# Optimization experiments

Hardware: AMD Instinct MI355X
Metric: run time of the kernel (lower is better)

Reference implementation:

```python
import math
import jax, jax.numpy as jnp
from jax import lax
import numpy as np


D_MODEL = 1024
BATCH = 2
SEQ = 8192
DEPTH = 4

GRID_W = 64
CTX_LEN = 256
EPS = 1e-6

DN_H = 4
DN_DK = 128
DN_DV = 128
SHORT_CONV = 3
GLA_H = 4
GLA_DK = 64
GLA_DV = 128
GLA_RANK = 16
GLA_TAU = 16.0
CHUNK = 64
REC_SIZES = (DN_H * DN_DK, DN_H * DN_DK, DN_H * DN_DV, DN_H * DN_DV, 2 * DN_H, 2 * DN_H,
             GLA_H * GLA_DK, GLA_H * GLA_DK, GLA_H * GLA_DV, GLA_H * GLA_DV, 2 * GLA_RANK)
REC_IN = sum(REC_SIZES)
REC_MIX = DN_H * DN_DV + GLA_H * GLA_DV

ATT_H = 8
ATT_KVH = 2
ATT_G = ATT_H // ATT_KVH
ATT_HD = 128
ATT_QKV = (ATT_H + 2 * ATT_KVH) * ATT_HD
Q_BLOCK = 128
ROPE_THETA = 10000.0
ROPE_PAIRS = ATT_HD // 4

D_FF = 2816
FFN_CONV = 3


def _rms(x):
    xf = x.astype(jnp.float32)
    return (xf * lax.rsqrt(jnp.mean(xf * xf, axis=-1, keepdims=True) + EPS)).astype(x.dtype)


def _l2n(x):
    return x * lax.rsqrt(jnp.sum(x * x, axis=-1, keepdims=True) + EPS)


def _modulate(h, shift, scale):
    return h * (1.0 + scale) + shift


def _ada(cond, w, b):
    m = (jax.nn.silu(cond) @ w + b)[:, None, :]
    return jnp.split(m, 6, axis=-1)


def _dwconv(x, w):
    K = w.shape[0]
    p = K // 2
    T = x.shape[1]
    xp = jnp.pad(x, ((0, 0), (p, p), (0, 0)))
    out = xp[:, 0:T] * w[0]
    for i in range(1, K):
        out = out + xp[:, i:i + T] * w[i]
    return out


def _heads(a, n_heads):
    B, T, _ = a.shape
    return jnp.swapaxes(a.reshape(B, T, n_heads, -1), 1, 2)


def _tokens(a):
    B, H, T, hd = a.shape
    return jnp.swapaxes(a, 1, 2).reshape(B, T, H * hd)


def _identity(a):
    return a


def _reverse(a):
    return jnp.flip(a, axis=2)


def _delta_chunked(q, k, v, g, beta, s0):
    B, H, T, _ = q.shape
    dv = v.shape[-1]
    n = T // CHUNK
    q, k, v = (a.reshape(B, H, n, CHUNK, a.shape[-1]) for a in (q, k, v))
    g, beta = (a.reshape(B, H, n, CHUNK) for a in (g, beta))
    G = jnp.cumsum(g, axis=-1)
    incl = jnp.tril(jnp.ones((CHUNK, CHUNK), bool))
    decay = jnp.exp(jnp.where(incl, G[..., :, None] - G[..., None, :], -jnp.inf))
    kb = k * beta[..., None]
    A = jnp.tril(jnp.einsum('bhnid,bhnjd->bhnij', kb, k) * decay, -1)
    eye = jnp.eye(CHUNK, dtype=q.dtype)
    tinv = lax.linalg.triangular_solve(eye + A, jnp.broadcast_to(eye, A.shape),
                                       left_side=True, lower=True, unit_diagonal=True)
    u = tinv @ (v * beta[..., None])
    w = tinv @ (kb * jnp.exp(G)[..., None])
    intra = jnp.einsum('bhnid,bhnjd->bhnij', q, k) * decay
    q_dec = q * jnp.exp(G)[..., None]
    k_dec = k * jnp.exp(G[..., -1:] - G)[..., None]
    g_last = jnp.exp(G[..., -1])

    def step(S, xs):
        qd, kd, w_c, u_c, a_c, gl = xs
        v_new = u_c - w_c @ S
        o = qd @ S + a_c @ v_new
        return S * gl[..., None, None] + jnp.swapaxes(kd, -1, -2) @ v_new, o

    xs = tuple(jnp.moveaxis(a, 2, 0) for a in (q_dec, k_dec, w, u, intra, g_last))
    S, o = lax.scan(step, s0, xs)
    return jnp.moveaxis(o, 0, 2).reshape(B, H, T, dv), S


def _gla_chunked(q, k, v, log_a, s0):
    B, H, T, _ = q.shape
    dv = v.shape[-1]
    n = T // CHUNK
    q, k, v, log_a = (a.reshape(B, H, n, CHUNK, a.shape[-1]) for a in (q, k, v, log_a))
    b = jnp.cumsum(log_a, axis=3)
    b_mid = b[:, :, :, CHUNK // 2:CHUNK // 2 + 1]
    att = jnp.tril(jnp.einsum('bhnid,bhnjd->bhnij', q * jnp.exp(b - b_mid), k * jnp.exp(b_mid - b)))
    o_intra = att @ v
    q_inter = q * jnp.exp(b)
    k_state = k * jnp.exp(b[..., -1:, :] - b)
    a_last = jnp.exp(b[..., -1, :])

    def step(S, xs):
        qd, kd, vc, al = xs
        o = qd @ S
        return S * al[..., :, None] + jnp.swapaxes(kd, -1, -2) @ vc, o

    xs = tuple(jnp.moveaxis(a, 2, 0) for a in (q_inter, k_state, v, a_last))
    S, o_inter = lax.scan(step, s0, xs)
    o = o_intra + jnp.moveaxis(o_inter, 0, 2)
    return o.reshape(B, H, T, dv), S


def _bidir_scan(scan_fn, shared_c, dir_c, shared_l, dir_l, state_shape):
    out_c = 0.0
    out_l = 0.0
    for d in range(2):
        f = _identity if d == 0 else _reverse
        args_c = [f(a) for a in shared_c] + [f(a[d]) for a in dir_c]
        args_l = [f(a) for a in shared_l] + [f(a[d]) for a in dir_l]
        o_c, s_c = scan_fn(*args_c, jnp.zeros(state_shape, jnp.float32))
        o_l, _ = scan_fn(*args_l, s_c)
        out_c = out_c + f(o_c)
        out_l = out_l + f(o_l)
    return out_c, out_l


def _recurrent_mixer(h_c, h_l, w_in, conv_w, a_log, dt_bias, dn_norm, gla_w2, gla_b2, gla_norm, w_out):
    offs = np.cumsum(REC_SIZES)[:-1].tolist()
    f32 = jnp.float32

    def prep(h):
        B, T, _ = h.shape
        dq, dk, dv, dz, da, db, gq, gk, gv, gr, gg = jnp.split(h @ w_in, offs, axis=-1)
        qkv = jax.nn.silu(_dwconv(jnp.concatenate([dq, dk, dv], axis=-1), conv_w)).astype(f32)
        dq, dk, dv = jnp.split(qkv, [DN_H * DN_DK, 2 * DN_H * DN_DK], axis=-1)
        dq = _l2n(_heads(dq, DN_H)) * DN_DK ** -0.5
        dk = _l2n(_heads(dk, DN_H))
        dv = _heads(dv, DN_H)
        g = -jnp.exp(a_log) * jax.nn.softplus(da.astype(f32).reshape(B, T, 2, DN_H) + dt_bias)
        beta = jax.nn.sigmoid(db.astype(f32).reshape(B, T, 2, DN_H))
        g = jnp.transpose(g, (2, 0, 3, 1))
        beta = jnp.transpose(beta, (2, 0, 3, 1))
        gq = _heads(gq.astype(f32), GLA_H) * GLA_DK ** -0.5
        gk = _heads(gk.astype(f32), GLA_H)
        gv = _heads(gv.astype(f32), GLA_H)
        la = jnp.einsum('btdr,drk->dbtk', gg.astype(f32).reshape(B, T, 2, GLA_RANK), gla_w2) + gla_b2[:, None, None, :]
        la = jax.nn.log_sigmoid(la) / GLA_TAU
        la = jnp.transpose(la.reshape(2, B, T, GLA_H, GLA_DK), (0, 1, 3, 2, 4))
        return (dq, dk, dv), (g, beta), (gq, gk, gv), (la,), _heads(dz, DN_H), _heads(gr, GLA_H)

    dn_sc, dn_dc, gla_sc, gla_dc, z_c, r_c = prep(h_c)
    dn_sl, dn_dl, gla_sl, gla_dl, z_l, r_l = prep(h_l)
    B = h_l.shape[0]
    dn_c, dn_l = _bidir_scan(_delta_chunked, dn_sc, dn_dc, dn_sl, dn_dl, (B, DN_H, DN_DK, DN_DV))
    gla_c, gla_l = _bidir_scan(_gla_chunked, gla_sc, gla_dc, gla_sl, gla_dl, (B, GLA_H, GLA_DK, GLA_DV))

    def merge(dn, gla, z, r, dtype):
        dn = _rms(dn) * dn_norm * jax.nn.silu(z)
        gla = _rms(gla) * gla_norm * jax.nn.silu(r)
        return jnp.concatenate([_tokens(dn), _tokens(gla)], axis=-1).astype(dtype) @ w_out

    return merge(dn_c, gla_c, z_c, r_c, h_c.dtype), merge(dn_l, gla_l, z_l, r_l, h_l.dtype)


def _rope_half(x, ang):
    x1, x2 = jnp.split(x.astype(jnp.float32), 2, axis=-1)
    cos = jnp.cos(ang)[:, None, :]
    sin = jnp.sin(ang)[:, None, :]
    return jnp.concatenate([x1 * cos - x2 * sin, x1 * sin + x2 * cos], axis=-1)


def _rope2d(x, ang_row, ang_col):
    xr, xc = jnp.split(x, 2, axis=-1)
    return jnp.concatenate([_rope_half(xr, ang_row), _rope_half(xc, ang_col)], axis=-1).astype(x.dtype)


def _attend(q, k, v):
    s = jnp.einsum('bqkgd,bskd->bkgqs', q.astype(jnp.float32), k.astype(jnp.float32)) * ATT_HD ** -0.5
    p = jax.nn.softmax(s, axis=-1)
    return jnp.einsum('bkgqs,bskd->bqkgd', p.astype(v.dtype), v)


def _attention_mixer(h_c, h_l, w_qkv, q_norm, k_norm, w_out, ang_row, ang_col, need_ctx):
    def prep(h, rotary):
        B, T, _ = h.shape
        q, k, v = jnp.split(h @ w_qkv, [ATT_H * ATT_HD, (ATT_H + ATT_KVH) * ATT_HD], axis=-1)
        q = _rms(q.reshape(B, T, ATT_H, ATT_HD)) * q_norm
        k = _rms(k.reshape(B, T, ATT_KVH, ATT_HD)) * k_norm
        if rotary:
            q = _rope2d(q, ang_row, ang_col)
            k = _rope2d(k, ang_row, ang_col)
        return q.reshape(B, T, ATT_KVH, ATT_G, ATT_HD), k, v.reshape(B, T, ATT_KVH, ATT_HD)

    qc, kc, vc = prep(h_c, False)
    ql, kl, vl = prep(h_l, True)
    keys = jnp.concatenate([kc, kl], axis=1)
    vals = jnp.concatenate([vc, vl], axis=1)
    B, T, _ = h_l.shape
    nb = T // Q_BLOCK
    qb = jnp.moveaxis(ql.reshape(B, nb, Q_BLOCK, ATT_KVH, ATT_G, ATT_HD), 1, 0)
    ol = lax.map(lambda qblk: _attend(qblk, keys, vals), qb)
    ol = jnp.moveaxis(ol, 0, 1).reshape(B, T, ATT_H * ATT_HD) @ w_out
    if need_ctx:
        oc = _attend(qc, kc, vc).reshape(B, h_c.shape[1], ATT_H * ATT_HD) @ w_out
    else:
        oc = None
    return oc, ol


def _conv_ffn(h, w_up, conv_w, w_down):
    gate, val = jnp.split(h @ w_up, 2, axis=-1)
    gate = _dwconv(gate, conv_w)
    return (jax.nn.silu(gate) * val) @ w_down


def setup_inputs(seed: int = 0) -> dict:
    key = jax.random.key(seed)
    ks = iter(jax.random.split(key, 32))
    f32 = jnp.float32

    def nrm(shape, scale):
        return jax.random.normal(next(ks), shape, f32) * scale

    def gain(shape):
        return 1.0 + nrm(shape, 0.02)

    NE = (DEPTH + 1) // 2
    NO = DEPTH // 2
    dt = jnp.exp(jax.random.uniform(next(ks), (NE, 2, DN_H), f32, math.log(1e-3), math.log(1e-1)))
    return {
        'x': nrm((BATCH, SEQ, D_MODEL), 1.0),
        'c': nrm((BATCH, D_MODEL), 1.0),
        'ctx': nrm((BATCH, CTX_LEN, D_MODEL), 1.0),
        'c_ctx': nrm((D_MODEL,), 1.0),
        'mod_w': nrm((DEPTH, D_MODEL, 6 * D_MODEL), 0.5 * D_MODEL ** -0.5),
        'mod_b': nrm((DEPTH, 6 * D_MODEL), 0.02),
        'rec_w_in': nrm((NE, D_MODEL, REC_IN), D_MODEL ** -0.5),
        'rec_conv': nrm((NE, SHORT_CONV, 2 * DN_H * DN_DK + DN_H * DN_DV), 0.5),
        'dn_a_log': jnp.log(jax.random.uniform(next(ks), (NE, 2, DN_H), f32, 1.0, 16.0)),
        'dn_dt_bias': dt + jnp.log(-jnp.expm1(-dt)),
        'dn_norm': gain((NE, DN_DV)),
        'gla_w2': nrm((NE, 2, GLA_RANK, GLA_H * GLA_DK), GLA_RANK ** -0.5),
        'gla_b2': nrm((NE, 2, GLA_H * GLA_DK), 0.1),
        'gla_norm': gain((NE, GLA_DV)),
        'rec_w_out': nrm((NE, REC_MIX, D_MODEL), REC_MIX ** -0.5),
        'att_w_qkv': nrm((NO, D_MODEL, ATT_QKV), D_MODEL ** -0.5),
        'att_q_norm': gain((NO, ATT_HD)),
        'att_k_norm': gain((NO, ATT_HD)),
        'att_w_out': nrm((NO, ATT_H * ATT_HD, D_MODEL), (ATT_H * ATT_HD) ** -0.5),
        'ffn_w_up': nrm((DEPTH, D_MODEL, 2 * D_FF), D_MODEL ** -0.5),
        'ffn_conv': nrm((DEPTH, FFN_CONV, D_FF), 0.5),
        'ffn_w_down': nrm((DEPTH, D_FF, D_MODEL), D_FF ** -0.5),
        'final_norm': gain((D_MODEL,)),
    }


def reference(x, c, ctx, c_ctx, mod_w, mod_b, rec_w_in, rec_conv, dn_a_log, dn_dt_bias, dn_norm,
              gla_w2, gla_b2, gla_norm, rec_w_out, att_w_qkv, att_q_norm, att_k_norm, att_w_out,
              ffn_w_up, ffn_conv, ffn_w_down, final_norm):
# ... rest of the reference not shown
```

## Files before the change

kernel.hip:

```cpp
#include <hip/hip_runtime.h>
#include <hip/hip_cooperative_groups.h>
#include <cstdio>
#include <cstdint>
namespace cg = cooperative_groups;

#ifndef MK_COOP
#define MK_COOP 1
#endif

typedef unsigned short bf16_t;
typedef short bf16x8 __attribute__((ext_vector_type(8)));
typedef short s16x4 __attribute__((ext_vector_type(4)));
typedef float f32x16 __attribute__((ext_vector_type(16)));
typedef float f32x8 __attribute__((ext_vector_type(8)));
typedef float f32x4 __attribute__((ext_vector_type(4)));
typedef unsigned u32x4 __attribute__((ext_vector_type(4)));
#define DI __device__ __forceinline__
#define LBAR() do { asm volatile("s_waitcnt lgkmcnt(0)" ::: "memory"); __builtin_amdgcn_s_barrier(); asm volatile("" ::: "memory"); } while (0)
#define MFMA32(a, b, c) __builtin_amdgcn_mfma_f32_32x32x16_bf16((a), (b), (c), 0, 0, 0)

constexpr int DM = 1024, TB = 8448, CTXL = 256, LAT = 8192, MROWS = 2 * TB;
constexpr int NCH = 132;
constexpr int DFF = 2816;
constexpr int NREC = 3840;
constexpr float EPSF = 1e-6f;

constexpr size_t AL(size_t x) { return (x + 255) / 256 * 256; }
constexpr size_t OFF_XRES = 0;
constexpr size_t OFF_HBF = OFF_XRES + AL((size_t)MROWS * DM * 4);
constexpr size_t OFF_WC = OFF_HBF + AL((size_t)MROWS * DM * 2);
constexpr size_t WC_W2 = (size_t)5632 * 1024 * 2;
constexpr size_t OFF_MODS = OFF_WC + AL(WC_W2 + (size_t)1024 * 2816 * 2);
constexpr size_t OFF_SM = OFF_MODS + AL((size_t)4 * 3 * 6144 * 4);
constexpr size_t OFF_GB = OFF_SM + AL((size_t)MROWS * 64 * 4);
constexpr size_t OFF_SC = OFF_GB + AL((size_t)MROWS * 16 * 4);
constexpr size_t OFF_GL = OFF_SC + AL((size_t)16 * NCH * 64 * 2 * 4);
constexpr size_t OFF_D = OFF_GL + AL((size_t)16 * NCH * 4);
constexpr size_t D_P1 = 0;
constexpr size_t D_W = 0;
constexpr size_t D_INTRA = D_W + (size_t)16 * NCH * 64 * 128 * 2;
constexpr size_t D_P2 = D_P1 + (size_t)MROWS * 1536 * 2;
constexpr size_t D_QQ = D_P2 + (size_t)MROWS * 2048 * 2;
constexpr size_t D_QK = D_QQ + (size_t)MROWS * 512 * 2;
constexpr size_t D_QV = D_QK + (size_t)MROWS * 512 * 2;
constexpr size_t D_DNO = D_QK;
constexpr size_t D_KT = D_QV + (size_t)MROWS * 512 * 2;
constexpr size_t D_GLAO = D_KT + (size_t)MROWS * 512 * 2;
constexpr size_t D_END_E = D_GLAO + (size_t)2 * MROWS * 512 * 2;
constexpr size_t D_END_F = (size_t)MROWS * 5632 * 2;
constexpr size_t OFF_B16_1 = OFF_D + (D_END_E > D_END_F ? D_END_E : D_END_F);
constexpr size_t B16_BYTES = (size_t)8 * NCH * 64 * 64 * 2;
constexpr size_t OFF_BAR = OFF_B16_1 + AL(B16_BYTES);
constexpr size_t WS_NEED = OFF_BAR + 3456 * 4;
constexpr int LDS_BYTES = 132 * 1024;

struct P {
  const float *x, *c, *ctx, *c_ctx, *mod_w, *mod_b, *rec_w_in, *rec_conv, *dn_a_log, *dn_dt_bias, *dn_norm, *gla_w2, *gla_b2, *gla_norm,
      *rec_w_out, *att_w_qkv, *att_q_norm, *att_k_norm, *att_w_out, *ffn_w_up, *ffn_conv, *ffn_w_down, *final_norm;
  float* out;
  char* ws;
};

DI int TIDX() { int t = threadIdx.x; asm volatile("" : "+v"(t)); return t; }
DI int BIDX() { int t = blockIdx.x; asm volatile("" : "+s"(t)); return t; }
DI int GDIM() { int t = gridDim.x; asm volatile("" : "+s"(t)); return t; }
DI float bf2f(bf16_t v) { return __uint_as_float(((unsigned)v) << 16); }
DI bf16_t f2bf(float x) { unsigned u = __float_as_uint(x); u += 0x7fffu + ((u >> 16) & 1u); return (bf16_t)(u >> 16); }
DI unsigned cvtpk(float lo, float hi) { unsigned r; asm volatile("v_cvt_pk_bf16_f32 %0, %1, %2" : "=v"(r) : "v"(lo), "v"(hi)); return r; }
DI int crow(int r, int hi) { return (r & 3) + 8 * (r >> 2) + 4 * hi; }
DI float siluf(float x) { return x / (1.f + expf(-x)); }
DI float sigmf(float x) { return 1.f / (1.f + expf(-x)); }
DI float softplusf(float x) { return fmaxf(x, 0.f) + log1pf(expf(-fabsf(x))); }
DI float wave_sum(float v) {
#pragma unroll
  for (int o = 32; o > 0; o >>= 1) v += __shfl_xor(v, o);
  return v;
}
DI int modrow_of(int R) { const int b = R >= TB ? 1 : 0; const int pp = R - b * TB; return pp < CTXL ? 2 : b; }
template <int KS>
DI f32x16 mma_rows(const bf16_t* arow, const bf16_t* brow, f32x16 acc) {
#pragma unroll
  for (int ks = 0; ks < KS; ++ks) {
    const bf16x8 a = *reinterpret_cast<const bf16x8*>(arow + ks * 16);
    const bf16x8 b = *reinterpret_cast<const bf16x8*>(brow + ks * 16);
    acc = MFMA32(a, b, acc);
  }
// ... 62 lines not shown
    __syncthreads();
}

__device__ __forceinline__ void ph_init(const P& p, char* lds) {
  const int tid = TIDX();
  float* sc = (float*)lds;
  float* red = sc + 3072;
  for (int i = tid; i < 3072; i += 512) { const int r = i >> 10, k = i & 1023; const float v = r < 2 ? p.c[r * 1024 + k] : p.c_ctx[k]; sc[i] = siluf(v); }
  __syncthreads();
  float* mods = (float*)(p.ws + OFF_MODS);
  for (int job = BIDX(); job < 192; job += GDIM()) {
    const int col = job * 128 + (tid & 127), kq = tid >> 7;
    const int L = col / 6144, cl = col - L * 6144;
    const float* w = p.mod_w + ((size_t)L * 1024 + kq * 256) * 6144 + cl;
    float a0 = 0.f, a1 = 0.f, a2 = 0.f;
#pragma unroll 8
    for (int k = 0; k < 256; ++k) { const float wv = w[(size_t)k * 6144]; const int kk = kq * 256 + k; a0 += sc[kk] * wv; a1 += sc[1024 + kk] * wv; a2 += sc[2048 + kk] * wv; }
    red[(kq * 3 + 0) * 128 + (tid & 127)] = a0; red[(kq * 3 + 1) * 128 + (tid & 127)] = a1; red[(kq * 3 + 2) * 128 + (tid & 127)] = a2;
    __syncthreads();
    if (tid < 384) { const int r = tid >> 7, cc = tid & 127; const int c2 = job * 128 + cc; const int L2 = c2 / 6144, cl2 = c2 - L2 * 6144;
      const float s = red[(0 * 3 + r) * 128 + cc] + red[(1 * 3 + r) * 128 + cc] + red[(2 * 3 + r) * 128 + cc] + red[(3 * 3 + r) * 128 + cc] + p.mod_b[L2 * 6144 + cl2];
      mods[((size_t)L2 * 3 + r) * 6144 + cl2] = s; }
    __syncthreads();
  }
  f32x4* xr = (f32x4*)(p.ws + OFF_XRES);
  for (size_t i = (size_t)BIDX() * 512 + tid; i < (size_t)MROWS * 256; i += (size_t)GDIM() * 512) {
    const int R = (int)(i >> 8), c4 = (int)(i & 255); const int b = R >= TB ? 1 : 0, pp = R - b * TB;
    const float* src = pp < CTXL ? p.ctx + ((size_t)b * CTXL + pp) * 1024 : p.x + ((size_t)b * LAT + (pp - CTXL)) * 1024;
    xr[i] = *(const f32x4*)(src + c4 * 4);
  }
}

DI int rec_src_col(int n) { if (n < 2048) return n; if (n < 3584) return n + 16; if (n < 3600) return 2048 + (n - 3584); if (n < 3632) return n; return -1; }
__device__ __forceinline__ void cvt_weight(const float* __restrict__ W, bf16_t* __restrict__ Wt, int K, int Nsrc, int Npad, bool perm) {
  const size_t items = (size_t)Npad * (K >> 3);
  for (size_t it = (size_t)BIDX() * 512 + TIDX(); it < items; it += (size_t)GDIM() * 512) {
    const int n = (int)(it % Npad), kb = (int)(it / Npad);
    const int s = perm ? rec_src_col(n) : n;
    float v[8];
#pragma unroll
    for (int j = 0; j < 8; ++j) v[j] = s >= 0 ? W[(size_t)(kb * 8 + j) * Nsrc + s] : 0.f;
    u32x4 w = {cvtpk(v[0], v[1]), cvtpk(v[2], v[3]), cvtpk(v[4], v[5]), cvtpk(v[6], v[7])};
    *(u32x4*)(Wt + (size_t)n * K + kb * 8) = w;
  }
}

__device__ __forceinline__ void ph_norm(const P& p, int L, int which) {
  const int tid = TIDX(), wid = tid >> 6, lane = tid & 63;
  const float* xr = (const float*)(p.ws + OFF_XRES);
  bf16_t* hb = (bf16_t*)(p.ws + OFF_HBF);
  const float* mods = (const float*)(p.ws + OFF_MODS) + (size_t)L * 3 * 6144;
  for (int R = BIDX() * 8 + wid; R < MROWS; R += GDIM() * 8) {
    const float* row = xr + (size_t)R * 1024;
    f32x4 v[4]; float ss = 0.f;
#pragma unroll
    for (int i = 0; i < 4; ++i) { v[i] = *(const f32x4*)(row + i * 256 + lane * 4); ss += v[i][0] * v[i][0] + v[i][1] * v[i][1] + v[i][2] * v[i][2] + v[i][3] * v[i][3]; }
    ss = wave_sum(ss);
    const float rs = rsqrtf(ss * (1.f / 1024.f) + EPSF);
    const float* mr = mods + (size_t)modrow_of(R) * 6144 + which * 3072;
#pragma unroll
    for (int i = 0; i < 4; ++i) { const int c0 = i * 256 + lane * 4; const f32x4 sh = *(const f32x4*)(mr + c0), scl = *(const f32x4*)(mr + 1024 + c0);
      float o[4];
#pragma unroll
      for (int j = 0; j < 4; ++j) o[j] = v[i][j] * rs * (1.f + scl[j]) + sh[j];
      uint2 w; w.x = cvtpk(o[0], o[1]); w.y = cvtpk(o[2], o[3]);
      *(uint2*)(hb + (size_t)R * 1024 + c0) = w; }
  }
}

struct EpiRec { bf16_t* P1; bf16_t* P2; float* SM;
  DI void operator()(int row, int col, float v) const {
    if (col < 1536) P1[(size_t)row * 1536 + col] = f2bf(v);
    else if (col < 3584) P2[(size_t)row * 2048 + (col - 1536)] = f2bf(v);
    else { const int lc = col - 3584; if (lc < 48) SM[(size_t)row * 64 + lc] = v; } } };
struct EpiBf { bf16_t* O; int ldc;
  DI void operator()(int row, int col, float v) const { O[(size_t)row * ldc + col] = f2bf(v); } };
struct EpiRes { float* X; const float* gate;
  DI void operator()(int row, int col, float v) const { float* q = X + (size_t)row * 1024 + col; *q = *q + gate[(size_t)modrow_of(row) * 6144 + col] * v; } };

template <class Epi>
__device__ __forceinline__ void gemm_phase(char* lds, const bf16_t* __restrict__ A, int lda, const bf16_t* __restrict__ Bt, int K, int nN, const Epi epi, bool skipctx = false) {
  const int tid = TIDX(), wid = tid >> 6, lane = tid & 63, r32 = lane & 31, hi = lane >> 5;
  const int wm = wid >> 1, wn = wid & 1;
  const int nk = K >> 6;
  constexpr int RS = 144, ASZ = 256 * RS, BSZ = 128 * RS, STG = ASZ + BSZ;
  const int ntiles = (skipctx ? 64 : MROWS / 256) * nN;
  const int srow = tid >> 3, spc = tid & 7;
  for (int t = BIDX(); t < ntiles; t += GDIM()) {
    int pm = t / nN; const int pn = t - pm * nN; if (skipctx) pm = pm + 1 + (pm >= 32 ? 1 : 0);
    const bf16_t* Ab = A + (size_t)(pm * 256 + srow) * lda + spc * 8;
    const bf16_t* Bb = Bt + (size_t)(pn * 128 + srow) * K + spc * 8;
    f32x16 acc00 = {}, acc01 = {}, acc10 = {}, acc11 = {};
    bf16x8 ra0, ra1, ra2, ra3, rb0, rb1;
#define GLOAD(kt) do { const int ko = (kt) * 64; ra0 = *(const bf16x8*)(Ab + ko); ra1 = *(const bf16x8*)(Ab + (size_t)64 * lda + ko); ra2 = *(const bf16x8*)(Ab + (size_t)128 * lda + ko); \
    ra3 = *(const bf16x8*)(Ab + (size_t)192 * lda + ko); rb0 = *(const bf16x8*)(Bb + ko); rb1 = *(const bf16x8*)(Bb + (size_t)64 * K + ko); } while (0)
#define SWRITE(buf) do { char* sb = lds + (buf) * STG + srow * RS + spc * 16; *(bf16x8*)(sb) = ra0; *(bf16x8*)(sb + 64 * RS) = ra1; *(bf16x8*)(sb + 128 * RS) = ra2; *(bf16x8*)(sb + 192 * RS) = ra3; \
    *(bf16x8*)(sb + ASZ) = rb0; *(bf16x8*)(sb + ASZ + 64 * RS) = rb1; } while (0)
    GLOAD(0); SWRITE(0); __syncthreads();
    for (int kt = 0; kt < nk; ++kt) {
// ... 490 lines not shown
        { f32x16 a0 = {}; a0 = mma_rows<4>(qe_ + (32 * mi + r32) * 72 + hi * 8, ke_ + r32 * 72 + hi * 8, a0); \
          _Pragma("unroll") for (int r = 0; r < 16; ++r) { const int ipl = crow(r, hi); attw[ipl * 72 + r32] = f2bf((mi == 1 || r32 <= ipl) ? a0[r] : 0.f); } \
          f32x16 a1 = {}; if (mi == 1) a1 = mma_rows<4>(qe_ + (32 + r32) * 72 + hi * 8, ke_ + (32 + r32) * 72 + hi * 8, a1); \
          _Pragma("unroll") for (int r = 0; r < 16; ++r) { const int ipl = crow(r, hi); attw[ipl * 72 + 32 + r32] = f2bf((mi == 1 && r32 <= ipl) ? a1[r] : 0.f); } } \
        asm volatile("s_waitcnt lgkmcnt(0)" ::: "memory"); \
        acc = mma_rows<4>(attw + r32 * 72 + hi * 8, vT_ + r32 * 72 + hi * 8, acc); \
        _Pragma("unroll") for (int r = 0; r < 16; ++r) { const int ip = 32 * mi + crow(r, hi), t = dir ? 63 - ip : ip; \
          GLAO[((size_t)dir * MROWS + Rb + t) * 512 + h * 128 + n0 + r32] = f2bf(acc[r]); } \
      } else { \
        const int di = wid - 6; \
        _Pragma("unroll") for (int r = 0; r < 16; ++r) accS[r] *= aL_[32 * di + crow(r, hi)]; \
        accS = mma_rows<4>(ksT_ + (32 * di + r32) * 72 + hi * 8, vT_ + r32 * 72 + hi * 8, accS); \
        _Pragma("unroll") for (int r = 0; r < 16; ++r) STw[r32 * 72 + 32 * di + crow(r, hi)] = f2bf(accS[r]); \
      } } while (0)
  GLA_LOAD(RA, 0);
  if (wid < 4) { GLA_PREP(RA, 0); }
  GLA_LOAD(RA, 1);
  LBAR();
  for (int n = 0; n < NCH; n += 2) {
    if (wid < 4) { GLA_PREP(RA, 1); } else { GLA_MMA(n, 0); }
    GLA_LOAD(RA, n + 2);
    LBAR();
    if (wid < 4) { if (n + 2 < NCH) { GLA_PREP(RA, 0); } } else { GLA_MMA(n + 1, 1); }
    GLA_LOAD(RA, n + 3);
    LBAR();
  }
#undef GLA_MMA
#undef GLA_LOAD
#undef GLA_HALF
#undef GLA_PREP
}

__device__ __forceinline__ void ph_merge(const P& p, int e) {
  const int tid = TIDX(), wid = tid >> 6, lane = tid & 63;
  const bf16_t* DNO = (const bf16_t*)(p.ws + OFF_D + D_DNO); const bf16_t* GLAO = (const bf16_t*)(p.ws + OFF_D + D_GLAO);
  const bf16_t* P2 = (const bf16_t*)(p.ws + OFF_D + D_P2); bf16_t* hb = (bf16_t*)(p.ws + OFF_HBF);
  for (int R = BIDX() * 8 + wid; R < MROWS; R += GDIM() * 8) {
#pragma unroll
    for (int g = 0; g < 8; ++g) {
      const bf16_t* src = g < 4 ? DNO : GLAO; const int hc = (g & 3) * 128 + lane * 2;
      const unsigned a = *(const unsigned*)(src + (size_t)R * 512 + hc), bq = *(const unsigned*)(src + ((size_t)MROWS + R) * 512 + hc);
      const float v0 = bf2f((bf16_t)(a & 0xffff)) + bf2f((bf16_t)(bq & 0xffff)), v1 = bf2f((bf16_t)(a >> 16)) + bf2f((bf16_t)(bq >> 16));
      const float ss = wave_sum(v0 * v0 + v1 * v1);
      const float rs = rsqrtf(ss * (1.f / 128.f) + EPSF);
      const float* nw = g < 4 ? p.dn_norm + e * 128 : p.gla_norm + e * 128;
      const unsigned zz = *(const unsigned*)(P2 + (size_t)R * 2048 + (g < 4 ? 0 : 1536) + hc);
      const float z0 = bf2f((bf16_t)(zz & 0xffff)), z1 = bf2f((bf16_t)(zz >> 16));
      const float o0 = v0 * rs * nw[lane * 2] * siluf(z0), o1 = v1 * rs * nw[lane * 2 + 1] * siluf(z1);
      *(unsigned*)(hb + (size_t)R * 1024 + g * 128 + lane * 2) = cvtpk(o0, o1);
    }
  }
}

__device__ __forceinline__ void ph_ffnact(const P& p, int L) {
  bf16_t* U = (bf16_t*)(p.ws + OFF_D);
  const float* cw = p.ffn_conv + (size_t)L * 3 * DFF;
  const size_t items = (size_t)MROWS * 352;
  for (size_t it = (size_t)BIDX() * 512 + TIDX(); it < items; it += (size_t)GDIM() * 512) {
    const int R = (int)(it / 352), c0 = (int)(it % 352) * 8; const int b = R >= TB ? 1 : 0, pp = R - b * TB;
    const bool hasp = !(pp == 0 || pp == CTXL), hasn = !(pp == CTXL - 1 || pp == TB - 1);
    const bf16x8 zc = *(const bf16x8*)(U + (size_t)R * 5632 + c0); bf16x8 zp = {}, zn = {};
    if (hasp) zp = *(const bf16x8*)(U + (size_t)(R - 1) * 5632 + c0);
    if (hasn) zn = *(const bf16x8*)(U + (size_t)(R + 1) * 5632 + c0);
    const bf16x8 vv = *(const bf16x8*)(U + (size_t)R * 5632 + DFF + c0);
    float o[8];
#pragma unroll
    for (int j = 0; j < 8; ++j) { const float a = bf2f((bf16_t)zp[j]) * cw[c0 + j] + bf2f((bf16_t)zc[j]) * cw[DFF + c0 + j] + bf2f((bf16_t)zn[j]) * cw[2 * DFF + c0 + j];
      o[j] = siluf(a) * bf2f((bf16_t)vv[j]); }
    u32x4 w = {cvtpk(o[0], o[1]), cvtpk(o[2], o[3]), cvtpk(o[4], o[5]), cvtpk(o[6], o[7])};
    *(u32x4*)(U + (size_t)R * 5632 + DFF + c0) = w;
  }
}

__device__ __forceinline__ void ph_qknorm(const P& p, int o) {
  const int tid = TIDX(), wid = tid >> 6, lane = tid & 63;
  bf16_t* QKV = (bf16_t*)(p.ws + OFF_D);
  const float* qn = p.att_q_norm + o * 128; const float* kn = p.att_k_norm + o * 128;
  const float invf = powf(10000.f, -(float)(lane & 31) / 32.f);
  for (int R = BIDX() * 8 + wid; R < MROWS; R += GDIM() * 8) {
    const int b = R >= TB ? 1 : 0, pp = R - b * TB; const bool lat = pp >= CTXL; const int t = pp - CTXL;
    float cr = 1.f, sr = 0.f, cc = 1.f, sn = 0.f;
    if (lat) { const float ar = (float)(t >> 6) * invf, ac = (float)(t & 63) * invf; cr = cosf(ar); sr = sinf(ar); cc = cosf(ac); sn = sinf(ac); }
    for (int hd = 0; hd < 10; ++hd) {
      bf16_t* base = QKV + (size_t)R * 1536 + hd * 128; const float* nw = hd < 8 ? qn : kn;
      float v0 = bf2f(base[lane]), v1 = bf2f(base[64 + lane]);
      const float ss = wave_sum(v0 * v0 + v1 * v1); const float rs = rsqrtf(ss * (1.f / 128.f) + EPSF);
      v0 = v0 * rs * nw[lane]; v1 = v1 * rs * nw[64 + lane];
      const float p0 = __shfl_xor(v0, 32), p1 = __shfl_xor(v1, 32);
      float o0, o1;
      if (lane < 32) { o0 = v0 * cr - p0 * sr; o1 = v1 * cc - p1 * sn; } else { o0 = p0 * sr + v0 * cr; o1 = p1 * sn + v1 * cc; }
      base[lane] = f2bf(o0); base[64 + lane] = f2bf(o1);
    }
  }
}

namespace at {
constexpr int D = 128, NW = 8, QBLK = 32, KVBLK = 64;
constexpr float SCALE = 0.088388347648318440f, THR = 8.f;
constexpr int LDQ = 1536, LDK = 1536, LDO = 1024;
constexpr size_t SHM_V = KVBLK * D * 2, SHM_K = KVBLK * D * 2;
#define KSWZ(row, colB) ((row) * 256 + ((colB) ^ (((row) & 7) << 4)))
#define SBAR() __builtin_amdgcn_sched_barrier(0)
DI void partialSM(f32x16& p0, f32x16& p1, float& m_reg, float& mn, float& alpha) {
  constexpr float C = SCALE * 1.4426950408889634f;
  float pmax = p0[0]; for (int r = 1; r < 16; ++r) pmax = fmaxf(pmax, p0[r]); for (int r = 0; r < 16; ++r) pmax = fmaxf(pmax, p1[r]);
  { auto rr = __builtin_amdgcn_permlane32_swap(__float_as_uint(pmax), __float_as_uint(pmax), false, false);
    pmax = fmaxf(__uint_as_float(rr[0]), __uint_as_float(rr[1])); }
  if (__builtin_expect(__all(pmax - m_reg <= THR / SCALE), 1)) { mn = m_reg; alpha = 1.f; }
  else { mn = fmaxf(m_reg, pmax); alpha = __builtin_amdgcn_exp2f((m_reg - mn) * C); m_reg = mn; }
  float mnC = -mn * C;
  for (int r = 0; r < 16; ++r) p0[r] = fmaf(p0[r], C, mnC); for (int r = 0; r < 16; ++r) p1[r] = fmaf(p1[r], C, mnC);
  for (int r = 0; r < 16; ++r) p0[r] = __builtin_amdgcn_exp2f(p0[r]);
}
DI void finishSM(f32x16& p0, f32x16& p1, float alpha, float& l_reg, bf16x8& pa0, bf16x8& pa1, bf16x8& pa2, bf16x8& pa3) {
  for (int r = 0; r < 16; ++r) p1[r] = __builtin_amdgcn_exp2f(p1[r]);
  float ps = 0; for (int r = 0; r < 16; ++r) ps += p0[r]; for (int r = 0; r < 16; ++r) ps += p1[r];
  { auto rr = __builtin_amdgcn_permlane32_swap(__float_as_uint(ps), __float_as_uint(ps), false, false);
    ps = __uint_as_float(rr[0]) + __uint_as_float(rr[1]); }
  l_reg = l_reg * alpha + ps;
#define PK4(PP, BASE, OUT) do { unsigned a0 = cvtpk(PP[BASE + 0], PP[BASE + 1]), a1 = cvtpk(PP[BASE + 2], PP[BASE + 3]);   \
    unsigned b0 = cvtpk(PP[BASE + 4], PP[BASE + 5]), b1 = cvtpk(PP[BASE + 6], PP[BASE + 7]);                              \
    auto r0 = __builtin_amdgcn_permlane32_swap(a0, b0, false, false); auto r1 = __builtin_amdgcn_permlane32_swap(a1, b1, false, false); \
    u32x4 w = {r0[0], r1[0], r0[1], r1[1]}; OUT = *reinterpret_cast<bf16x8*>(&w); } while (0)
  PK4(p0, 0, pa0); PK4(p0, 8, pa1); PK4(p1, 0, pa2); PK4(p1, 8, pa3);
// ... 98 lines not shown
    const int kvh = h >> 2;
    const bf16_t* Kh = QKV + (size_t)b * TB * 1536 + 1024 + kvh * 128;
    const bf16_t* Vh = QKV + (size_t)b * TB * 1536 + 1280 + kvh * 128;
    at::attn_dense_body(QKV + qrow * 1536 + h * 128, Kh, Vh, hb + qrow * 1024 + h * 128, seq, lds);
    __syncthreads();
  }
}

__device__ __forceinline__ void ph_final(const P& p) {
  const int tid = TIDX(), wid = tid >> 6, lane = tid & 63;
  const float* xr = (const float*)(p.ws + OFF_XRES);
  for (int q = BIDX() * 8 + wid; q < 2 * LAT; q += GDIM() * 8) {
    const int b = q >> 13, t = q & (LAT - 1); const float* row = xr + ((size_t)b * TB + CTXL + t) * 1024;
    f32x4 v[4]; float ss = 0.f;
#pragma unroll
    for (int i = 0; i < 4; ++i) { v[i] = *(const f32x4*)(row + i * 256 + lane * 4); ss += v[i][0] * v[i][0] + v[i][1] * v[i][1] + v[i][2] * v[i][2] + v[i][3] * v[i][3]; }
    ss = wave_sum(ss); const float rs = rsqrtf(ss * (1.f / 1024.f) + EPSF);
#pragma unroll
    for (int i = 0; i < 4; ++i) { const int c0 = i * 256 + lane * 4; const f32x4 g = *(const f32x4*)(p.final_norm + c0); f32x4 o = v[i] * rs * g; *(f32x4*)(p.out + (size_t)q * 1024 + c0) = o; }
  }
}

constexpr int NPHASES = 42;
#ifndef ONLY_PH
#define ONLY_PH -1
#endif
#define EN(x) (ONLY_PH < 0 || ONLY_PH == (x))
#ifndef PROBE_REP
#define PROBE_REP -1
#endif
#define RUN(cls, ...) do { if (EN(cls)) { for (int rep_ = 0; rep_ < ((PROBE_REP == (cls)) ? 2 : 1); ++rep_) { if (rep_) xcd_barrier(*xbp); __VA_ARGS__; } } } while (0)
__device__ __forceinline__ void run_phase(const P& p0, int ph, char* lds, const XcdBarrier* xbp) {
  P p = p0; asm volatile("" : "+s"(p.ws));
  if (ph == 0) { RUN(0, ph_init(p, lds)); return; }
  if (ph == NPHASES - 1) { if (EN(11)) ph_final(p); return; }
  const int q = ph - 1; int L, sub;
  if (q < 11) { L = 0; sub = q; } else if (q < 20) { L = 1; sub = q - 11; } else if (q < 31) { L = 2; sub = q - 20; } else { L = 3; sub = q - 31; }
  const bool even = (L & 1) == 0; const int e = L >> 1;
  bf16_t* W1 = (bf16_t*)(p.ws + OFF_WC); bf16_t* W2 = (bf16_t*)(p.ws + OFF_WC + WC_W2);
  bf16_t* hb = (bf16_t*)(p.ws + OFF_HBF); float* xr = (float*)(p.ws + OFF_XRES);
  const float* mods = (const float*)(p.ws + OFF_MODS) + (size_t)L * 3 * 6144;
  int fs = even ? sub - 7 : sub - 5;
  if (fs >= 0) {
    if (fs == 0) { RUN(1, ph_norm(p, L, 1); cvt_weight(p.ffn_w_up + (size_t)L * 1024 * 5632, W1, 1024, 5632, 5632, false); cvt_weight(p.ffn_w_down + (size_t)L * DFF * 1024, W2, DFF, 1024, 1024, false)); }
    else if (fs == 1) { RUN(2, gemm8(lds, hb, 1024, W1, 1024, 5632, L == 3, EpiBf8{(bf16_t*)(p.ws + OFF_D), 5632})); }
    else if (fs == 2) { if (EN(8)) ph_ffnact(p, L); }
    else { if (EN(2)) gemm8(lds, (const bf16_t*)(p.ws + OFF_D) + DFF, 5632, W2, DFF, 1024, L == 3, EpiRes8{xr, mods + 5 * 1024}); }
    return;
  }
  if (even) {
    switch (sub) {
      case 0: RUN(1, ph_norm(p, L, 0); cvt_weight(p.rec_w_in + (size_t)e * 1024 * 3632, W1, 1024, 3632, NREC, true); cvt_weight(p.rec_w_out + (size_t)e * 1024 * 1024, W2, 1024, 1024, 1024, false)); break;
      case 1: RUN(2, gemm8(lds, hb, 1024, W1, 1024, NREC, false, EpiRec8{(bf16_t*)(p.ws + OFF_D + D_P1), (bf16_t*)(p.ws + OFF_D + D_P2), (float*)(p.ws + OFF_SM)})); break;
      case 2: RUN(3, ph_dnprep(p, lds, e)); break;
      case 3: RUN(4, ph_dn_d1(p, lds); ph_gla_b(p, lds, e)); break;
      case 4: RUN(5, if (BIDX() < 64) { dn_scan(p, lds, BIDX()); } else if (BIDX() < 128) { gla_scan(p, lds, BIDX() - 64, e); });
        if (PROBE_REP == 55) { xcd_barrier(*xbp); if (BIDX() < 64) { dn_scan(p, lds, BIDX()); } }
        if (PROBE_REP == 56) { xcd_barrier(*xbp); if (BIDX() >= 64 && BIDX() < 128) { gla_scan(p, lds, BIDX() - 64, e); } }
        break;
      case 5: RUN(7, ph_merge(p, e)); break;
      case 6: if (EN(2)) gemm8(lds, hb, 1024, W2, 1024, 1024, false, EpiRes8{xr, mods + 2 * 1024}); break;
    }
  } else {
    const int o = L >> 1;
    switch (sub) {
      case 0: RUN(1, ph_norm(p, L, 0); cvt_weight(p.att_w_qkv + (size_t)o * 1024 * 1536, W1, 1024, 1536, 1536, false); cvt_weight(p.att_w_out + (size_t)o * 1024 * 1024, W2, 1024, 1024, 1024, false)); break;
      case 1: RUN(2, gemm8(lds, hb, 1024, W1, 1024, 1536, false, EpiBf8{(bf16_t*)(p.ws + OFF_D), 1536})); break;
      case 2: if (EN(9)) ph_qknorm(p, o); break;
      case 3: RUN(10, ph_attn(p, lds, L != 3)); break;
      case 4: if (EN(2)) gemm8(lds, hb, 1024, W2, 1024, 1024, L == 3, EpiRes8{xr, mods + 2 * 1024}); break;
    }
  }
}

template <bool COOP>
__global__ void __launch_bounds__(512, 1) mk_kernel(P p, int ph0, int ph1) {
  extern __shared__ __attribute__((aligned(16))) char smem[];
  if constexpr (COOP) {
    if (ph0 < 0) cg::this_grid().sync();
    volatile LAS unsigned* st = (volatile LAS unsigned*)(smem + LDS_BYTES);
    if (threadIdx.x < 4) st[threadIdx.x] = 0u;
    __syncthreads();
    XcdBarrier xb = xcd_barrier_post((unsigned*)(p.ws + OFF_BAR), st);
    for (int ph = ph0; ph < ph1; ++ph) {
      run_phase(p, ph, smem, &xb);
      if (ph + 1 < ph1) xcd_barrier(xb);
      if (PROBE_REP == 99 && ph == 0) { for (int q = 0; q < 20; ++q) xcd_barrier(xb); }
    }
  } else {
    for (int ph = ph0; ph < ph1; ++ph) run_phase(p, ph, smem, nullptr);
  }
}

extern "C" void kernel_launch(void* const* d_in, const int* in_sizes, int n_in, void* d_out, int out_size, void* d_ws, size_t ws_size, hipStream_t stream) {
  if (n_in != 23 || ws_size < WS_NEED) { fprintf(stderr, "kernel_launch: bad n_in %d or ws %zu < %zu\n", n_in, ws_size, (size_t)WS_NEED); return; }
  P p{};
  const float** f = (const float**)&p;
  for (int i = 0; i < 23; ++i) f[i] = (const float*)d_in[i];
  p.out = (float*)d_out; p.ws = (char*)d_ws;
  static int inited = 0, grid_blocks = 0;
  if (!inited) {
    hipFuncSetAttribute((const void*)mk_kernel<true>, hipFuncAttributeMaxDynamicSharedMemorySize, LDS_BYTES + 16);
    hipFuncSetAttribute((const void*)mk_kernel<false>, hipFuncAttributeMaxDynamicSharedMemorySize, LDS_BYTES);
// ... 18 lines not shown
```

Before: 5.979 ms.

## Prefetch weight conversion into earlier phases and vectorize row-norm kernels

Weight fp32-to-bf16 conversion moves out of the norm phases and runs after the preceding output GEMM, using blocks beyond the first eight. The aim is to hide it behind GEMM tail imbalance, and a third weight buffer (W3) lets the out-projection weights coexist with the next layer's weights. ph_norm, ph_merge and ph_qknorm now process four rows per wave with 16-lane groups and wide vector loads. qknorm also uses an LDS cos/sin table instead of per-row transcendentals. The cost is extra workspace and more load on the GEMM phase's blocks, and the new buffer reuse raises a risk of overwriting weights a concurrent GEMM still reads.

```diff
diff --git a/kernel.hip b/kernel.hip
--- a/kernel.hip
+++ b/kernel.hip
@@ -51,7 +51,8 @@
 constexpr size_t OFF_B16_1 = OFF_D + (D_END_E > D_END_F ? D_END_E : D_END_F);
 constexpr size_t B16_BYTES = (size_t)8 * NCH * 64 * 64 * 2;
 constexpr size_t OFF_BAR = OFF_B16_1 + AL(B16_BYTES);
-constexpr size_t WS_NEED = OFF_BAR + 3456 * 4;
+constexpr size_t OFF_W3 = OFF_BAR + AL(3456 * 4);
+constexpr size_t WS_NEED = OFF_W3 + (size_t)1024 * 1024 * 2;
 constexpr int LDS_BYTES = 132 * 1024;
 
 struct P {
@@ -180,9 +181,11 @@
 }
 
 DI int rec_src_col(int n) { if (n < 2048) return n; if (n < 3584) return n + 16; if (n < 3600) return 2048 + (n - 3584); if (n < 3632) return n; return -1; }
-__device__ __forceinline__ void cvt_weight(const float* __restrict__ W, bf16_t* __restrict__ Wt, int K, int Nsrc, int Npad, bool perm) {
+__device__ __forceinline__ void cvt_weight(const float* __restrict__ W, bf16_t* __restrict__ Wt, int K, int Nsrc, int Npad, bool perm, int skipb) {
   const size_t items = (size_t)Npad * (K >> 3);
-  for (size_t it = (size_t)BIDX() * 512 + TIDX(); it < items; it += (size_t)GDIM() * 512) {
+  const int bid = BIDX() - skipb, nb = GDIM() - skipb;
+  if (bid < 0) return;
+  for (size_t it = (size_t)bid * 512 + TIDX(); it < items; it += (size_t)nb * 512) {
     const int n = (int)(it % Npad), kb = (int)(it / Npad);
     const int s = perm ? rec_src_col(n) : n;
     float v[8];
@@ -194,25 +197,29 @@
 }
 
 __device__ __forceinline__ void ph_norm(const P& p, int L, int which) {
-  const int tid = TIDX(), wid = tid >> 6, lane = tid & 63;
+  const int tid = TIDX(), wid = tid >> 6, lane = tid & 63, l16 = lane & 15, sub = lane >> 4;
   const float* xr = (const float*)(p.ws + OFF_XRES);
   bf16_t* hb = (bf16_t*)(p.ws + OFF_HBF);
   const float* mods = (const float*)(p.ws + OFF_MODS) + (size_t)L * 3 * 6144;
-  for (int R = BIDX() * 8 + wid; R < MROWS; R += GDIM() * 8) {
-    const float* row = xr + (size_t)R * 1024;
-    f32x4 v[4]; float ss = 0.f;
-#pragma unroll
-    for (int i = 0; i < 4; ++i) { v[i] = *(const f32x4*)(row + i * 256 + lane * 4); ss += v[i][0] * v[i][0] + v[i][1] * v[i][1] + v[i][2] * v[i][2] + v[i][3] * v[i][3]; }
-    ss = wave_sum(ss);
+  for (int R4 = (BIDX() * 8 + wid) * 4; R4 < MROWS; R4 += GDIM() * 32) {
+    const int R = R4 + sub;
+    const float* row = xr + (size_t)R * 1024 + l16 * 4;
+    f32x4 v[16]; float ss = 0.f;
+#pragma unroll
+    for (int i = 0; i < 16; ++i) v[i] = *(const f32x4*)(row + i * 64);
+#pragma unroll
+    for (int i = 0; i < 16; ++i) ss += v[i][0] * v[i][0] + v[i][1] * v[i][1] + v[i][2] * v[i][2] + v[i][3] * v[i][3];
+    ss += __shfl_xor(ss, 1); ss += __shfl_xor(ss, 2); ss += __shfl_xor(ss, 4); ss += __shfl_xor(ss, 8);
     const float rs = rsqrtf(ss * (1.f / 1024.f) + EPSF);
-    const float* mr = mods + (size_t)modrow_of(R) * 6144 + which * 3072;
-#pragma unroll
-    for (int i = 0; i < 4; ++i) { const int c0 = i * 256 + lane * 4; const f32x4 sh = *(const f32x4*)(mr + c0), scl = *(const f32x4*)(mr + 1024 + c0);
+    const float* mr = mods + (size_t)modrow_of(R) * 6144 + which * 3072 + l16 * 4;
+    bf16_t* dst = hb + (size_t)R * 1024 + l16 * 4;
+#pragma unroll
+    for (int i = 0; i < 16; ++i) { const f32x4 sh = *(const f32x4*)(mr + i * 64), scl = *(const f32x4*)(mr + 1024 + i * 64);
       float o[4];
 #pragma unroll
       for (int j = 0; j < 4; ++j) o[j] = v[i][j] * rs * (1.f + scl[j]) + sh[j];
       uint2 w; w.x = cvtpk(o[0], o[1]); w.y = cvtpk(o[2], o[3]);
-      *(uint2*)(hb + (size_t)R * 1024 + c0) = w; }
+      *(uint2*)(dst + i * 64) = w; }
   }
 }
 
@@ -769,22 +776,28 @@
 }
 
 __device__ __forceinline__ void ph_merge(const P& p, int e) {
-  const int tid = TIDX(), wid = tid >> 6, lane = tid & 63;
+  const int tid = TIDX(), wid = tid >> 6, lane = tid & 63, l16 = lane & 15, sub = lane >> 4;
   const bf16_t* DNO = (const bf16_t*)(p.ws + OFF_D + D_DNO); const bf16_t* GLAO = (const bf16_t*)(p.ws + OFF_D + D_GLAO);
   const bf16_t* P2 = (const bf16_t*)(p.ws + OFF_D + D_P2); bf16_t* hb = (bf16_t*)(p.ws + OFF_HBF);
-  for (int R = BIDX() * 8 + wid; R < MROWS; R += GDIM() * 8) {
+  f32x8 nwd = *(const f32x8*)(p.dn_norm + e * 128 + l16 * 8), nwg = *(const f32x8*)(p.gla_norm + e * 128 + l16 * 8);
+  for (int R4 = (BIDX() * 8 + wid) * 4; R4 < MROWS; R4 += GDIM() * 32) {
+    const size_t R = R4 + sub;
+    bf16x8 a[8], bq[8], zz[8];
+#pragma unroll
+    for (int g = 0; g < 8; ++g) { const bf16_t* src = g < 4 ? DNO : GLAO; const int hc = (g & 3) * 128 + l16 * 8;
+      a[g] = *(const bf16x8*)(src + R * 512 + hc); bq[g] = *(const bf16x8*)(src + ((size_t)MROWS + R) * 512 + hc);
+      zz[g] = *(const bf16x8*)(P2 + R * 2048 + (g < 4 ? 0 : 1536) + hc); }
 #pragma unroll
     for (int g = 0; g < 8; ++g) {
-      const bf16_t* src = g < 4 ? DNO : GLAO; const int hc = (g & 3) * 128 + lane * 2;
-      const unsigned a = *(const unsigned*)(src + (size_t)R * 512 + hc), bq = *(const unsigned*)(src + ((size_t)MROWS + R) * 512 + hc);
-      const float v0 = bf2f((bf16_t)(a & 0xffff)) + bf2f((bf16_t)(bq & 0xffff)), v1 = bf2f((bf16_t)(a >> 16)) + bf2f((bf16_t)(bq >> 16));
-      const float ss = wave_sum(v0 * v0 + v1 * v1);
+      float v[8]; float ss = 0.f;
+#pragma unroll
+      for (int j = 0; j < 8; ++j) { v[j] = bf2f((bf16_t)a[g][j]) + bf2f((bf16_t)bq[g][j]); ss += v[j] * v[j]; }
+      ss += __shfl_xor(ss, 1); ss += __shfl_xor(ss, 2); ss += __shfl_xor(ss, 4); ss += __shfl_xor(ss, 8);
       const float rs = rsqrtf(ss * (1.f / 128.f) + EPSF);
-      const float* nw = g < 4 ? p.dn_norm + e * 128 : p.gla_norm + e * 128;
-      const unsigned zz = *(const unsigned*)(P2 + (size_t)R * 2048 + (g < 4 ? 0 : 1536) + hc);
-      const float z0 = bf2f((bf16_t)(zz & 0xffff)), z1 = bf2f((bf16_t)(zz >> 16));
-      const float o0 = v0 * rs * nw[lane * 2] * siluf(z0), o1 = v1 * rs * nw[lane * 2 + 1] * siluf(z1);
-      *(unsigned*)(hb + (size_t)R * 1024 + g * 128 + lane * 2) = cvtpk(o0, o1);
+      float o[8];
+#pragma unroll
+      for (int j = 0; j < 8; ++j) o[j] = v[j] * rs * (g < 4 ? nwd[j] : nwg[j]) * siluf(bf2f((bf16_t)zz[g][j]));
+      *(u32x4*)(hb + R * 1024 + g * 128 + l16 * 8) = (u32x4){cvtpk(o[0], o[1]), cvtpk(o[2], o[3]), cvtpk(o[4], o[5]), cvtpk(o[6], o[7])};
     }
   }
 }
@@ -809,24 +822,36 @@
   }
 }
 
-__device__ __forceinline__ void ph_qknorm(const P& p, int o) {
-  const int tid = TIDX(), wid = tid >> 6, lane = tid & 63;
+__device__ __forceinline__ void ph_qknorm(const P& p, char* lds, int o) {
+  const int tid = TIDX(), wid = tid >> 6, lane = tid & 63, l16 = lane & 15, sub = lane >> 4;
   bf16_t* QKV = (bf16_t*)(p.ws + OFF_D);
-  const float* qn = p.att_q_norm + o * 128; const float* kn = p.att_k_norm + o * 128;
-  const float invf = powf(10000.f, -(float)(lane & 31) / 32.f);
-  for (int R = BIDX() * 8 + wid; R < MROWS; R += GDIM() * 8) {
-    const int b = R >= TB ? 1 : 0, pp = R - b * TB; const bool lat = pp >= CTXL; const int t = pp - CTXL;
-    float cr = 1.f, sr = 0.f, cc = 1.f, sn = 0.f;
-    if (lat) { const float ar = (float)(t >> 6) * invf, ac = (float)(t & 63) * invf; cr = cosf(ar); sr = sinf(ar); cc = cosf(ac); sn = sinf(ac); }
+  float* tab = (float*)lds;
+  for (int i = tid; i < 4096; i += 512) { const int pos = i >> 5, f = i & 31; const float ang = (float)pos * powf(10000.f, -(float)f / 32.f); tab[2 * i] = cosf(ang); tab[2 * i + 1] = sinf(ang); }
+  __syncthreads();
+  const f32x8 qn = *(const f32x8*)(p.att_q_norm + o * 128 + l16 * 8), kn = *(const f32x8*)(p.att_k_norm + o * 128 + l16 * 8);
+  const int f0 = (l16 & 3) * 8;
+  for (int R4 = (BIDX() * 8 + wid) * 4; R4 < MROWS; R4 += GDIM() * 32) {
+    const int R = R4 + sub; const int b = R >= TB ? 1 : 0, pp = R - b * TB; const bool lat = pp >= CTXL; const int t = lat ? pp - CTXL : 0;
+    const int pos = (l16 < 8) ? (t >> 6) : (t & 63);
+    bf16_t* base = QKV + (size_t)R * 1536 + l16 * 8;
+    bf16x8 x[10];
+#pragma unroll
+    for (int hd = 0; hd < 10; ++hd) x[hd] = *(const bf16x8*)(base + hd * 128);
+    float cs[8], sn[8];
+#pragma unroll
+    for (int j = 0; j < 8; ++j) { const float2 t2 = *(const float2*)(tab + 2 * (pos * 32 + f0 + j)); cs[j] = lat ? t2.x : 1.f; sn[j] = lat ? t2.y : 0.f; }
+#pragma unroll
     for (int hd = 0; hd < 10; ++hd) {
-      bf16_t* base = QKV + (size_t)R * 1536 + hd * 128; const float* nw = hd < 8 ? qn : kn;
-      float v0 = bf2f(base[lane]), v1 = bf2f(base[64 + lane]);
-      const float ss = wave_sum(v0 * v0 + v1 * v1); const float rs = rsqrtf(ss * (1.f / 128.f) + EPSF);
-      v0 = v0 * rs * nw[lane]; v1 = v1 * rs * nw[64 + lane];
-      const float p0 = __shfl_xor(v0, 32), p1 = __shfl_xor(v1, 32);
-      float o0, o1;
-      if (lane < 32) { o0 = v0 * cr - p0 * sr; o1 = v1 * cc - p1 * sn; } else { o0 = p0 * sr + v0 * cr; o1 = p1 * sn + v1 * cc; }
-      base[lane] = f2bf(o0); base[64 + lane] = f2bf(o1);
+      float v[8]; float ss = 0.f;
+#pragma unroll
+      for (int j = 0; j < 8; ++j) { v[j] = bf2f((bf16_t)x[hd][j]); ss += v[j] * v[j]; }
+      ss += __shfl_xor(ss, 1); ss += __shfl_xor(ss, 2); ss += __shfl_xor(ss, 4); ss += __shfl_xor(ss, 8);
+      const float rs = rsqrtf(ss * (1.f / 128.f) + EPSF);
+      float ov[8];
+#pragma unroll
+      for (int j = 0; j < 8; ++j) { v[j] = v[j] * rs * (hd < 8 ? qn[j] : kn[j]); const float pr = __shfl_xor(v[j], 4);
+        ov[j] = (l16 & 4) ? (pr * sn[j] + v[j] * cs[j]) : (v[j] * cs[j] - pr * sn[j]); }
+      *(u32x4*)(base + hd * 128) = (u32x4){cvtpk(ov[0], ov[1]), cvtpk(ov[2], ov[3]), cvtpk(ov[4], ov[5]), cvtpk(ov[6], ov[7])};
     }
   }
 }
@@ -991,7 +1016,6 @@
 #define RUN(cls, ...) do { if (EN(cls)) { for (int rep_ = 0; rep_ < ((PROBE_REP == (cls)) ? 2 : 1); ++rep_) { if (rep_) xcd_barrier(*xbp); __VA_ARGS__; } } } while (0)
 __device__ __forceinline__ void run_phase(const P& p0, int ph, char* lds, const XcdBarrier* xbp) {
   P p = p0; asm volatile("" : "+s"(p.ws));
-  if (ph == 0) { RUN(0, ph_init(p, lds)); return; }
   if (ph == NPHASES - 1) { if (EN(11)) ph_final(p); return; }
   const int q = ph - 1; int L, sub;
   if (q < 11) { L = 0; sub = q; } else if (q < 20) { L = 1; sub = q - 11; } else if (q < 31) { L = 2; sub = q - 20; } else { L = 3; sub = q - 31; }
@@ -999,17 +1023,22 @@
   bf16_t* W1 = (bf16_t*)(p.ws + OFF_WC); bf16_t* W2 = (bf16_t*)(p.ws + OFF_WC + WC_W2);
   bf16_t* hb = (bf16_t*)(p.ws + OFF_HBF); float* xr = (float*)(p.ws + OFF_XRES);
   const float* mods = (const float*)(p.ws + OFF_MODS) + (size_t)L * 3 * 6144;
+  bf16_t* W3 = (bf16_t*)(p.ws + OFF_W3);
+#define CVT_MIX(LL, skipb) do { const int L_ = (LL); if ((L_ & 1) == 0) { cvt_weight(p.rec_w_in + (size_t)(L_ >> 1) * 1024 * 3632, W1, 1024, 3632, NREC, true, skipb); cvt_weight(p.rec_w_out + (size_t)(L_ >> 1) * 1024 * 1024, W3, 1024, 1024, 1024, false, skipb); } \
+    else { cvt_weight(p.att_w_qkv + (size_t)(L_ >> 1) * 1024 * 1536, W1, 1024, 1536, 1536, false, skipb); cvt_weight(p.att_w_out + (size_t)(L_ >> 1) * 1024 * 1024, W3, 1024, 1024, 1024, false, skipb); } } while (0)
+#define CVT_FFN(LL, skipb) do { const int L_ = (LL); cvt_weight(p.ffn_w_up + (size_t)L_ * 1024 * 5632, W1, 1024, 5632, 5632, false, skipb); cvt_weight(p.ffn_w_down + (size_t)L_ * DFF * 1024, W2, DFF, 1024, 1024, false, skipb); } while (0)
+  if (ph == 0) { RUN(0, ph_init(p, lds); CVT_MIX(0, 0)); return; }
   int fs = even ? sub - 7 : sub - 5;
   if (fs >= 0) {
-    if (fs == 0) { RUN(1, ph_norm(p, L, 1); cvt_weight(p.ffn_w_up + (size_t)L * 1024 * 5632, W1, 1024, 5632, 5632, false); cvt_weight(p.ffn_w_down + (size_t)L * DFF * 1024, W2, DFF, 1024, 1024, false)); }
+    if (fs == 0) { RUN(1, ph_norm(p, L, 1)); }
     else if (fs == 1) { RUN(2, gemm8(lds, hb, 1024, W1, 1024, 5632, L == 3, EpiBf8{(bf16_t*)(p.ws + OFF_D), 5632})); }
     else if (fs == 2) { if (EN(8)) ph_ffnact(p, L); }
-    else { if (EN(2)) gemm8(lds, (const bf16_t*)(p.ws + OFF_D) + DFF, 5632, W2, DFF, 1024, L == 3, EpiRes8{xr, mods + 5 * 1024}); }
+    else { if (EN(2)) { gemm8(lds, (const bf16_t*)(p.ws + OFF_D) + DFF, 5632, W2, DFF, 1024, L == 3, EpiRes8{xr, mods + 5 * 1024}); if (L < 3) CVT_MIX(L + 1, 8); } }
     return;
   }
   if (even) {
     switch (sub) {
-      case 0: RUN(1, ph_norm(p, L, 0); cvt_weight(p.rec_w_in + (size_t)e * 1024 * 3632, W1, 1024, 3632, NREC, true); cvt_weight(p.rec_w_out + (size_t)e * 1024 * 1024, W2, 1024, 1024, 1024, false)); break;
+      case 0: RUN(1, ph_norm(p, L, 0)); break;
       case 1: RUN(2, gemm8(lds, hb, 1024, W1, 1024, NREC, false, EpiRec8{(bf16_t*)(p.ws + OFF_D + D_P1), (bf16_t*)(p.ws + OFF_D + D_P2), (float*)(p.ws + OFF_SM)})); break;
       case 2: RUN(3, ph_dnprep(p, lds, e)); break;
       case 3: RUN(4, ph_dn_d1(p, lds); ph_gla_b(p, lds, e)); break;
@@ -1018,16 +1047,16 @@
         if (PROBE_REP == 56) { xcd_barrier(*xbp); if (BIDX() >= 64 && BIDX() < 128) { gla_scan(p, lds, BIDX() - 64, e); } }
         break;
       case 5: RUN(7, ph_merge(p, e)); break;
-      case 6: if (EN(2)) gemm8(lds, hb, 1024, W2, 1024, 1024, false, EpiRes8{xr, mods + 2 * 1024}); break;
+      case 6: if (EN(2)) { gemm8(lds, hb, 1024, W3, 1024, 1024, false, EpiRes8{xr, mods + 2 * 1024}); CVT_FFN(L, 8); } break;
     }
   } else {
     const int o = L >> 1;
     switch (sub) {
-      case 0: RUN(1, ph_norm(p, L, 0); cvt_weight(p.att_w_qkv + (size_t)o * 1024 * 1536, W1, 1024, 1536, 1536, false); cvt_weight(p.att_w_out + (size_t)o * 1024 * 1024, W2, 1024, 1024, 1024, false)); break;
+      case 0: RUN(1, ph_norm(p, L, 0)); break;
       case 1: RUN(2, gemm8(lds, hb, 1024, W1, 1024, 1536, false, EpiBf8{(bf16_t*)(p.ws + OFF_D), 1536})); break;
-      case 2: if (EN(9)) ph_qknorm(p, o); break;
+      case 2: if (EN(9)) ph_qknorm(p, lds, o); break;
       case 3: RUN(10, ph_attn(p, lds, L != 3)); break;
-      case 4: if (EN(2)) gemm8(lds, hb, 1024, W2, 1024, 1024, L == 3, EpiRes8{xr, mods + 2 * 1024}); break;
+      case 4: if (EN(2)) { gemm8(lds, hb, 1024, W3, 1024, 1024, L == 3, EpiRes8{xr, mods + 2 * 1024}); CVT_FFN(L, L == 3 ? 0 : 8); } break;
     }
   }
 }
```

Measured after the change: 5.817 ms. -2.7%, faster.
